# Kernel tuning notes

Measured on AMD Instinct MI355X. Metric: run time of the kernel, lower is better.

Reference implementation:

```python
import jax
import jax.numpy as jnp
from jax import lax
import numpy as np

D_MODEL = 1024
BATCH = 1
SEQ = 16384
DEPTH = 1

POOL_WIDTH = D_MODEL
POOL_GROUPS = 4
POOL_GROUP_WIDTH = POOL_WIDTH // POOL_GROUPS
POOL_WINDOWS = (2, 4, 8, 16)
GLA_HEADS = 4
GLA_KEY_WIDTH = D_MODEL // 2
GLA_VALUE_WIDTH = D_MODEL
GLA_HEAD_K = GLA_KEY_WIDTH // GLA_HEADS
GLA_HEAD_V = GLA_VALUE_WIDTH // GLA_HEADS
GLA_GATE_RANK = 16
GLA_GATE_NORMALIZER = 16.0
GLA_CHUNK = 64
RMS_EPS = 1e-6
IN_SPLITS = (POOL_WIDTH, POOL_WIDTH, GLA_KEY_WIDTH, GLA_KEY_WIDTH, GLA_VALUE_WIDTH, GLA_VALUE_WIDTH, GLA_GATE_RANK, GLA_GATE_RANK, D_MODEL, D_MODEL)
IN_WIDTH = sum(IN_SPLITS)


def rms_norm(x, g):
    xf = x.astype(jnp.float32)
    xf = xf * lax.rsqrt(jnp.mean(xf * xf, axis=-1, keepdims=True) + RMS_EPS)
    return (xf * g.astype(jnp.float32)).astype(x.dtype)


def multiscale_pool(u):
    b, s, _ = u.shape
    ug = u.reshape(b, s, POOL_GROUPS, POOL_GROUP_WIDTH).astype(jnp.float32)
    csum = jnp.concatenate([jnp.zeros_like(ug[:, :1]), jnp.cumsum(ug, axis=1)], axis=1)
    pos = jnp.arange(s)
    outs = []
    for gi, w in enumerate(POOL_WINDOWS):
        lo = jnp.clip(pos - w // 2, 0, s)
        hi = jnp.clip(pos + w // 2, 0, s)
        cs = csum[:, :, gi]
        window_sum = jnp.take(cs, hi, axis=1) - jnp.take(cs, lo, axis=1)
        count = (hi - lo).astype(jnp.float32)[None, :, None]
        outs.append(window_sum / count - ug[:, :, gi])
    return jnp.stack(outs, axis=2).astype(u.dtype)


def gla_chunked(q, k, v, log_a, include_diag):
    b, s, h, dk = q.shape
    dv = v.shape[-1]
    n = s // GLA_CHUNK
    f32 = jnp.float32
    q = q.astype(f32).reshape(b, n, GLA_CHUNK, h, dk)
    k = k.astype(f32).reshape(b, n, GLA_CHUNK, h, dk)
    v = v.astype(f32).reshape(b, n, GLA_CHUNK, h, dv)
    la = log_a.astype(f32).reshape(b, n, GLA_CHUNK, h, dk)
    cum = jnp.cumsum(la, axis=2)
    q_dec = q * jnp.exp(cum)
    k_inv = k * jnp.exp(-cum)
    k_end = k * jnp.exp(cum[:, :, -1:] - cum)
    mask = jnp.tril(jnp.ones((GLA_CHUNK, GLA_CHUNK), dtype=bool), k=0 if include_diag else -1)
    scores = jnp.einsum('bnihd,bnjhd->bnhij', q_dec, k_inv)
    scores = jnp.where(mask, scores, 0.0)
    o_intra = jnp.einsum('bnhij,bnjhv->bnihv', scores, v)
    chunk_kv = jnp.einsum('bnjhd,bnjhv->nbhdv', k_end, v)
    chunk_decay = jnp.moveaxis(jnp.exp(cum[:, :, -1]), 1, 0)

    def step(state, inp):
        d, kv = inp
        return d[..., None] * state + kv, state

    _, states = lax.scan(step, jnp.zeros((b, h, dk, dv), f32), (chunk_decay, chunk_kv))
    o_inter = jnp.einsum('bnihd,nbhdv->bnihv', q_dec, states)
    return (o_intra + o_inter).reshape(b, s, h, dv)


def setup_inputs(seed: int = 0) -> dict:
    key = jax.random.key(seed)
    ks = jax.random.split(key, 20)

    def nrm(k, shape, scale):
        return jax.random.normal(k, shape, jnp.float32) * scale

    L = DEPTH
    return {
        "x": nrm(ks[0], (BATCH, SEQ, D_MODEL), 1.0),
        "c": nrm(ks[1], (BATCH, D_MODEL), 1.0),
        "w_ada": nrm(ks[2], (L, D_MODEL, 3 * D_MODEL), 0.5 * D_MODEL ** -0.5),
        "b_ada": nrm(ks[3], (L, 3 * D_MODEL), 0.02),
        "g_pre": 1.0 + nrm(ks[4], (L, D_MODEL), 0.02),
        "g_post": 1.0 + nrm(ks[5], (L, D_MODEL), 0.02),
        "w_in": nrm(ks[6], (L, D_MODEL, IN_WIDTH), D_MODEL ** -0.5),
        "pool_w": nrm(ks[7], (L, POOL_GROUPS, POOL_GROUP_WIDTH, POOL_GROUP_WIDTH), POOL_GROUP_WIDTH ** -0.5),
        "pool_scale": 1.0 + nrm(ks[8], (L, POOL_WIDTH), 0.02),
        "gk_up_fwd": nrm(ks[9], (L, GLA_GATE_RANK, GLA_KEY_WIDTH), GLA_GATE_RANK ** -0.5),
        "gk_bias_fwd": nrm(ks[10], (L, GLA_KEY_WIDTH), 0.02),
        "gk_up_bwd": nrm(ks[11], (L, GLA_GATE_RANK, GLA_KEY_WIDTH), GLA_GATE_RANK ** -0.5),
        "gk_bias_bwd": nrm(ks[12], (L, GLA_KEY_WIDTH), 0.02),
        "gla_norm_g": 1.0 + nrm(ks[13], (L, GLA_HEAD_V), 0.02),
        "w_proj_pool": nrm(ks[14], (L, POOL_WIDTH, D_MODEL), POOL_WIDTH ** -0.5),
        "w_proj_gla": nrm(ks[15], (L, GLA_VALUE_WIDTH, D_MODEL), GLA_VALUE_WIDTH ** -0.5),
        "w_out": nrm(ks[16], (L, D_MODEL, D_MODEL), D_MODEL ** -0.5),
    }


def reference(x, c, w_ada, b_ada, g_pre, g_post, w_in, pool_w, pool_scale, gk_up_fwd, gk_bias_fwd, gk_up_bwd, gk_bias_bwd, gla_norm_g, w_proj_pool, w_proj_gla, w_out):
    b, s, _ = x.shape
    split_idx = [int(v) for v in np.cumsum(IN_SPLITS)[:-1]]
    for l in range(DEPTH):
        ada = jax.nn.silu(c) @ w_ada[l] + b_ada[l]
        shift, scale, gate = jnp.split(ada[:, None, :], 3, axis=-1)
        h = rms_norm(x, g_pre[l]) * (1.0 + scale) + shift
        proj = h @ w_in[l]
        (p_in, p_gate, q, k, v, gla_gate, lr_f, lr_b, bg_pool, bg_gla) = jnp.split(proj, split_idx, axis=-1)

        pooled = multiscale_pool(p_in)
        a = jnp.einsum('bsgc,gcd->bsgd', pooled, pool_w[l]).reshape(b, s, POOL_WIDTH) * pool_scale[l]
        y_pool = (a * jax.nn.silu(p_gate)) @ w_proj_pool[l]

        q = q.reshape(b, s, GLA_HEADS, GLA_HEAD_K) * (GLA_HEAD_K ** -0.5)
        k = k.reshape(b, s, GLA_HEADS, GLA_HEAD_K)
        v = v.reshape(b, s, GLA_HEADS, GLA_HEAD_V)
        la_f = (jax.nn.log_sigmoid((lr_f @ gk_up_fwd[l] + gk_bias_fwd[l]).astype(jnp.float32)) / GLA_GATE_NORMALIZER).reshape(b, s, GLA_HEADS, GLA_HEAD_K)
        la_b = (jax.nn.log_sigmoid((lr_b @ gk_up_bwd[l] + gk_bias_bwd[l]).astype(jnp.float32)) / GLA_GATE_NORMALIZER).reshape(b, s, GLA_HEADS, GLA_HEAD_K)
        o_f = gla_chunked(q, k, v, la_f, True)
        o_b = jnp.flip(gla_chunked(jnp.flip(q, 1), jnp.flip(k, 1), jnp.flip(v, 1), jnp.flip(la_b, 1), False), 1)
        o = rms_norm((o_f + o_b).astype(x.dtype), gla_norm_g[l]).reshape(b, s, GLA_VALUE_WIDTH)
        y_gla = (o * jax.nn.silu(gla_gate)) @ w_proj_gla[l]

        merged = jax.nn.sigmoid(bg_pool) * y_pool + jax.nn.sigmoid(bg_gla) * y_gla
        out = merged @ w_out[l]
        x = x + gate * rms_norm(out, g_post[l])
    return x
```

## Files before the change

kernel.hip:

```cpp
#include <hip/hip_runtime.h>
#include <hip/hip_cooperative_groups.h>
#include <cstdio>
#include <cstdint>
namespace cg = cooperative_groups;

#ifndef ONE_LAUNCH
#define ONE_LAUNCH 0
#endif

#define LAS __attribute__((address_space(3)))
typedef unsigned short bf16_t;
typedef short bf16x8 __attribute__((ext_vector_type(8)));
typedef float f32x4 __attribute__((ext_vector_type(4)));
typedef unsigned u32x4 __attribute__((ext_vector_type(4)));
typedef unsigned u32x2 __attribute__((ext_vector_type(2)));

constexpr int S = 16384, D = 1024, NPROJ = 7168, KW = 512, HK = 128, HV = 256, NH = 4, RANK = 16;
constexpr int CH = 64, SCN = 4, NSC = S / (CH * SCN);
constexpr float RMS_EPS = 1e-6f;
constexpr int NTHREADS = 512, NWAVES = 8;
constexpr int LDS_BYTES = 135168;

constexpr size_t MiB = 1u << 20;
constexpr size_t WS_CTL = 0, CTL_ZERO_BYTES = 128 * 1024;
constexpr size_t WS_ADA = 0, WS_ROWSQ = 16 * 1024, WS_BAR = 96 * 1024;
constexpr size_t WS_WIN = 1 * MiB;
constexpr size_t WS_WPP = 16 * MiB, WS_WPG = 18 * MiB, WS_WOUT = 20 * MiB, WS_POOLW = 22 * MiB;
constexpr size_t WS_LR = 23 * MiB;
constexpr size_t WS_LTOT = 25 * MiB;
constexpr size_t WS_PIN = 26 * MiB, WS_SPG = 58 * MiB, WS_Q = 90 * MiB, WS_K = 106 * MiB, WS_V = 122 * MiB, WS_SGG = 154 * MiB, WS_SBP = 186 * MiB, WS_SBG = 218 * MiB;
constexpr size_t WS_STATES = 26 * MiB;
constexpr size_t WS_END = 250 * MiB;

__device__ __forceinline__ unsigned cvt_pk_bf16(float lo, float hi) { unsigned r; asm volatile("v_cvt_pk_bf16_f32 %0, %1, %2" : "=v"(r) : "v"(lo), "v"(hi)); return r; }
__device__ __forceinline__ float bflo(unsigned u) { return __builtin_bit_cast(float, u << 16); }
__device__ __forceinline__ float bfhi(unsigned u) { return __builtin_bit_cast(float, u & 0xffff0000u); }
__device__ __forceinline__ float bf1(bf16_t u) { return __builtin_bit_cast(float, (unsigned)u << 16); }
__device__ __forceinline__ float sigmoidf_(float x) { return __builtin_amdgcn_rcpf(1.f + __expf(-x)); }
__device__ __forceinline__ float wave_sum(float v) {
#pragma unroll
    for (int o = 1; o < 64; o <<= 1) v += __shfl_xor(v, o);
    return v;
}

namespace pg8 {
constexpr int BM = 256, BK = 64, HALF = 128, HTB = HALF * BK * 2, NXCD = 8, WGM = 8;
__host__ __device__ __forceinline__ int lds_byte(int r, int c) { const int st = (r >> 4) * 2 + (c >> 5), rr = r & 15, cc = c & 31, ob = rr * 64 + cc * 2; return st * 1024 + (ob ^ (((ob >> 9) & 1) << 5)); }
__host__ __device__ __forceinline__ void stage_rc(int b, int& R, int& C) { const int st = b / 1024, sb = b % 1024, swz = sb ^ (((sb >> 9) & 1) << 5); R = (st >> 1) * 16 + swz / 64; C = (st & 1) * 32 + (swz % 64) / 2; }
__host__ __device__ __forceinline__ int perm32(int rho) { const int n = rho >> 4, i = rho & 15; return 8 * (i >> 2) + 4 * n + (i & 3); }

struct Unit { int pm, pn; };
struct Gemm { const bf16_t* A; const bf16_t* Bt; int M, N, K, lda, a_pn_off; };

struct StaticOrder {
    int nM, nN, nwg, G, c;
    __device__ void init(int M, int N, int G_, int c_) { nM = M / BM; nN = N / BM; nwg = nM * nN; G = G_; c = c_; }
    __device__ bool next(int i, Unit& u) const {
        const long L = (long)i * G + c; if (L >= nwg) return false;
        int wgid = (int)L; { const int q = nwg / NXCD, r = nwg % NXCD, xcd = wgid % NXCD, off = wgid / NXCD; wgid = (xcd < r ? xcd * (q + 1) : r * (q + 1) + (xcd - r) * q) + off; }
        const int nig = WGM * nN, gid = wgid / nig, fm = gid * WGM, gsz = (nM - fm) < WGM ? (nM - fm) : WGM;
        u.pm = fm + ((wgid % nig) % gsz); u.pn = (wgid % nig) / gsz; return true;
    }
};

template <class Epi>
__device__ __forceinline__ void gemm_phase(LAS unsigned char* lds, const Gemm g, const StaticOrder& S, const Epi& E) {
    const int tid = threadIdx.x, wid = __builtin_amdgcn_readfirstlane(tid >> 6), lane = tid & 63, wr = wid >> 2, wc = wid & 3, fr = lane & 15, fq = lane >> 4;
    const int K = g.K, nt = K / BK, lda = g.lda;
    unsigned voffA[2], voffB[2];
#pragma unroll
    for (int i = 0; i < 2; ++i) { int R, C; stage_rc(tid * 16 + i * 8192, R, C); const int Rb = (R & ~31) + perm32(R & 31);
        voffA[i] = (unsigned)(R * lda + C) * 2u; voffB[i] = (unsigned)(Rb * K + C) * 2u; }
    const size_t kstep = (size_t)(BK * 2);
    const size_t hstepA = (size_t)HALF * lda * 2, hstepB = (size_t)HALF * K * 2;
    const size_t tstepA = 2 * hstepA, tstepB = 2 * hstepB;
    const unsigned ldsw = (unsigned)wid * 1024u;
    const int aoff = lds_byte(wr * 64 + fr, fq * 8), boff = lds_byte(wc * 32 + fr, fq * 8);
#define PG8_SA(b, h) (((b) * 2 + (h)) * HTB)
#define PG8_SB(b, h) ((4 + (b) * 2 + (h)) * HTB)
#define PG8_STAGE(bufoff, gbase, voff) do { _Pragma("unroll") for (int _i = 0; _i < 2; ++_i) \
        __builtin_amdgcn_global_load_lds((const unsigned*)((const char*)(gbase) + (voff)[_i]), (LAS unsigned*)(lds + (bufoff) + ldsw + _i * 8192), 16, 0, 0); } while (0)
#define PG8_LDA(dst, b, h) do { _Pragma("unroll") for (int m = 0; m < 4; ++m) _Pragma("unroll") for (int k = 0; k < 2; ++k) dst[m][k] = *(const LAS bf16x8*)(lds + PG8_SA(b, h) + aoff + m * 2048 + k * 1024); } while (0)
#define PG8_LDB(dst, b, h) do { _Pragma("unroll") for (int n = 0; n < 2; ++n) _Pragma("unroll") for (int k = 0; k < 2; ++k) dst[n][k] = *(const LAS bf16x8*)(lds + PG8_SB(b, h) + boff + n * 2048 + k * 1024); } while (0)
#define PG8_MMA(ai, bj, At, Bt) do { __builtin_amdgcn_s_setprio(1); _Pragma("unroll") for (int m = 0; m < 4; ++m) _Pragma("unroll") for (int n = 0; n < 2; ++n) _Pragma("unroll") for (int k = 0; k < 2; ++k) \
        acc[ai][bj][m][n] = __builtin_amdgcn_mfma_f32_16x16x32_bf16(Bt[n][k], At[m][k], acc[ai][bj][m][n], 0, 0, 0); __builtin_amdgcn_s_setprio(0); } while (0)
#define PG8_WAIT_V(n) asm volatile("s_waitcnt vmcnt(" #n ")" ::: "memory")
#define PG8_WAIT_L(n) asm volatile("s_waitcnt lgkmcnt(" #n ")" ::: "memory")
#define PG8_BAR __builtin_amdgcn_s_barrier()
#define PG8_SCHED __builtin_amdgcn_sched_barrier(0)
    Unit cur, nxt; int ui = 0;
    if (!S.next(0, cur)) return;
    f32x4 acc[2][2][4][2];
#pragma unroll
    for (int a = 0; a < 2; ++a)
#pragma unroll
        for (int b = 0; b < 2; ++b)
#pragma unroll
            for (int m = 0; m < 4; ++m)
#pragma unroll
                for (int n = 0; n < 2; ++n) acc[a][b][m][n] = (f32x4){0.f, 0.f, 0.f, 0.f};
    bf16x8 At[4][2], B0[2][2], B1[2][2];
    const char* cA = (const char*)g.A + (size_t)cur.pm * tstepA + (size_t)cur.pn * g.a_pn_off * 2; const char* cB = (const char*)g.Bt + (size_t)cur.pn * tstepB;
    PG8_STAGE(PG8_SB(0, 0), cB, voffB); PG8_STAGE(PG8_SB(0, 1), cB + hstepB, voffB); PG8_STAGE(PG8_SA(0, 0), cA, voffA); PG8_STAGE(PG8_SA(0, 1), cA + hstepA, voffA);
    if (wr == 1) PG8_BAR;
    PG8_WAIT_V(2); PG8_BAR;
    PG8_STAGE(PG8_SB(1, 0), cB + kstep, voffB); PG8_STAGE(PG8_SA(1, 0), cA + kstep, voffA); PG8_STAGE(PG8_SB(1, 1), cB + hstepB + kstep, voffB);
    PG8_WAIT_V(6); PG8_BAR;
    for (;;) {
        const bool has_next = S.next(ui + 1, nxt);
        const char* nA = has_next ? (const char*)g.A + (size_t)nxt.pm * tstepA + (size_t)nxt.pn * g.a_pn_off * 2 : cA; const char* nB = has_next ? (const char*)g.Bt + (size_t)nxt.pn * tstepB : cB;
        for (int t = 0; t < nt; t += 2) {
            const bool last = (t == nt - 2);
            const char* a1 = cA + (size_t)(t + 1) * kstep;
            const char* a2 = last ? nA : cA + (size_t)(t + 2) * kstep; const char* b2 = last ? nB : cB + (size_t)(t + 2) * kstep;
            const char* a3 = a2 + kstep; const char* b3 = b2 + kstep;
            PG8_LDB(B0, 0, 0); PG8_LDB(B1, 0, 1); PG8_SCHED; PG8_LDA(At, 0, 0); PG8_STAGE(PG8_SA(1, 1), a1 + hstepA, voffA);
            PG8_WAIT_V(8); PG8_WAIT_L(0); PG8_BAR; PG8_MMA(0, 0, At, B0); PG8_MMA(0, 1, At, B1); PG8_BAR; PG8_SCHED;
            PG8_LDA(At, 0, 1); PG8_STAGE(PG8_SB(0, 0), b2, voffB); PG8_STAGE(PG8_SB(0, 1), b2 + hstepB, voffB); PG8_STAGE(PG8_SA(0, 0), a2, voffA);
            PG8_WAIT_V(8); PG8_WAIT_L(0); PG8_BAR; PG8_MMA(1, 0, At, B0); PG8_MMA(1, 1, At, B1); PG8_BAR; PG8_SCHED;
            PG8_LDB(B0, 1, 0); PG8_LDB(B1, 1, 1); PG8_SCHED; PG8_LDA(At, 1, 0); PG8_STAGE(PG8_SA(0, 1), a2 + hstepA, voffA);
            PG8_WAIT_V(8); PG8_WAIT_L(0); PG8_BAR; PG8_MMA(0, 0, At, B0); PG8_MMA(0, 1, At, B1); PG8_BAR; PG8_SCHED;
            PG8_LDA(At, 1, 1); PG8_STAGE(PG8_SB(1, 0), b3, voffB); PG8_STAGE(PG8_SB(1, 1), b3 + hstepB, voffB); PG8_STAGE(PG8_SA(1, 0), a3, voffA);
            PG8_WAIT_V(8); PG8_WAIT_L(0); PG8_BAR; PG8_MMA(1, 0, At, B0); PG8_MMA(1, 1, At, B1); PG8_BAR; PG8_SCHED;
        }
        if (wr == 0) PG8_BAR;
        E(acc, cur, wr, wc, fr, fq);
        if (!has_next) break;
#pragma unroll
        for (int a = 0; a < 2; ++a)
#pragma unroll
            for (int b = 0; b < 2; ++b)
#pragma unroll
                for (int m = 0; m < 4; ++m)
#pragma unroll
                    for (int n = 0; n < 2; ++n) acc[a][b][m][n] = (f32x4){0.f, 0.f, 0.f, 0.f};
        cur = nxt; cA = nA; cB = nB; ++ui;
        if (wr == 1) PG8_BAR;
    }
    PG8_WAIT_V(0);
    PG8_BAR;
#undef PG8_SA
#undef PG8_SB
#undef PG8_STAGE
#undef PG8_LDA
#undef PG8_LDB
#undef PG8_MMA
#undef PG8_WAIT_V
#undef PG8_WAIT_L
#undef PG8_BAR
#undef PG8_SCHED
}

__device__ __forceinline__ u32x4 pack8(f32x4 v0, f32x4 v1) { u32x4 w; w.x = cvt_pk_bf16(v0[0], v0[1]); w.y = cvt_pk_bf16(v0[2], v0[3]); w.z = cvt_pk_bf16(v1[0], v1[1]); w.w = cvt_pk_bf16(v1[2], v1[3]); return w; }
__device__ __forceinline__ void unpack8(u32x4 w, f32x4& v0, f32x4& v1) { v0 = (f32x4){bflo(w.x), bfhi(w.x), bflo(w.y), bfhi(w.y)}; v1 = (f32x4){bflo(w.z), bfhi(w.z), bflo(w.w), bfhi(w.w)}; }

struct EpiProj {
    unsigned char* ws;
    __device__ __forceinline__ void operator()(const f32x4 (&acc)[2][2][4][2], const Unit& u, int wr, int wc, int fr, int fq) const {
        const int t = u.pn; size_t off; int pitch, colt, act; float sc = 1.f;
        if (t < 4)       { off = WS_PIN; pitch = D;  colt = t * 256;        act = 0; }
        else if (t < 8)  { off = WS_SPG; pitch = D;  colt = (t - 4) * 256;  act = 1; }
        else if (t < 10) { off = WS_Q;   pitch = KW; colt = (t - 8) * 256;  act = 0; sc = 0.08838834764831845f; }
        else if (t < 12) { off = WS_K;   pitch = KW; colt = (t - 10) * 256; act = 0; }
        else if (t < 16) { off = WS_V;   pitch = D;  colt = (t - 12) * 256; act = 0; }
        else if (t < 20) { off = WS_SGG; pitch = D;  colt = (t - 16) * 256; act = 1; }
        else if (t < 24) { off = WS_SBP; pitch = D;  colt = (t - 20) * 256; act = 2; }
        else             { off = WS_SBG; pitch = D;  colt = (t - 24) * 256; act = 2; }
        bf16_t* base = (bf16_t*)(ws + off);
        const int row0 = u.pm * BM + wr * 64 + fr, col0 = colt + wc * 32 + 8 * fq;
#pragma unroll
        for (int ai = 0; ai < 2; ++ai)
#pragma unroll
            for (int m = 0; m < 4; ++m) { bf16_t* rowp = base + (size_t)(row0 + ai * HALF + m * 16) * pitch + col0;
#pragma unroll
                for (int bj = 0; bj < 2; ++bj) { f32x4 v0 = acc[ai][bj][m][0], v1 = acc[ai][bj][m][1];
                    if (act == 1) {
#pragma unroll
                        for (int e = 0; e < 4; ++e) { v0[e] = v0[e] * sigmoidf_(v0[e]); v1[e] = v1[e] * sigmoidf_(v1[e]); }
                    } else if (act == 2) {
#pragma unroll
                        for (int e = 0; e < 4; ++e) { v0[e] = sigmoidf_(v0[e]); v1[e] = sigmoidf_(v1[e]); }
                    } else { v0 = v0 * sc; v1 = v1 * sc; }
                    *(u32x4*)(rowp + bj * HALF) = pack8(v0, v1); } }
    }
};
struct EpiPool {
    const bf16_t* spg; bf16_t* a2; const float* pscale;
    __device__ __forceinline__ void operator()(const f32x4 (&acc)[2][2][4][2], const Unit& u, int wr, int wc, int fr, int fq) const {
        const int row0 = u.pm * BM + wr * 64 + fr, col0 = u.pn * BM + wc * 32 + 8 * fq;
        f32x4 ps[2][2];
#pragma unroll
        for (int bj = 0; bj < 2; ++bj) { ps[bj][0] = *(const f32x4*)(pscale + col0 + bj * HALF); ps[bj][1] = *(const f32x4*)(pscale + col0 + bj * HALF + 4); }
#pragma unroll
        for (int ai = 0; ai < 2; ++ai)
#pragma unroll
            for (int m = 0; m < 4; ++m) { const size_t ro = (size_t)(row0 + ai * HALF + m * 16) * D + col0;
#pragma unroll
                for (int bj = 0; bj < 2; ++bj) { f32x4 g0, g1; unpack8(*(const u32x4*)(spg + ro + bj * HALF), g0, g1);
                    f32x4 v0 = acc[ai][bj][m][0] * ps[bj][0] * g0, v1 = acc[ai][bj][m][1] * ps[bj][1] * g1;
                    *(u32x4*)(a2 + ro + bj * HALF) = pack8(v0, v1); } }
    }
};
struct EpiYPool {
    bf16_t* sbp;
    __device__ __forceinline__ void operator()(const f32x4 (&acc)[2][2][4][2], const Unit& u, int wr, int wc, int fr, int fq) const {
        const int row0 = u.pm * BM + wr * 64 + fr, col0 = u.pn * BM + wc * 32 + 8 * fq;
#pragma unroll
        for (int ai = 0; ai < 2; ++ai)
#pragma unroll
            for (int m = 0; m < 4; ++m) { const size_t ro = (size_t)(row0 + ai * HALF + m * 16) * D + col0;
#pragma unroll
                for (int bj = 0; bj < 2; ++bj) { f32x4 g0, g1; unpack8(*(const u32x4*)(sbp + ro + bj * HALF), g0, g1);
                    *(u32x4*)(sbp + ro + bj * HALF) = pack8(acc[ai][bj][m][0] * g0, acc[ai][bj][m][1] * g1); } }
    }
};
struct EpiYGla {
    const bf16_t* sbp; bf16_t* sbg;
    __device__ __forceinline__ void operator()(const f32x4 (&acc)[2][2][4][2], const Unit& u, int wr, int wc, int fr, int fq) const {
        const int row0 = u.pm * BM + wr * 64 + fr, col0 = u.pn * BM + wc * 32 + 8 * fq;
#pragma unroll
        for (int ai = 0; ai < 2; ++ai)
#pragma unroll
            for (int m = 0; m < 4; ++m) { const size_t ro = (size_t)(row0 + ai * HALF + m * 16) * D + col0;
#pragma unroll
                for (int bj = 0; bj < 2; ++bj) { f32x4 g0, g1, p0, p1; unpack8(*(const u32x4*)(sbg + ro + bj * HALF), g0, g1); unpack8(*(const u32x4*)(sbp + ro + bj * HALF), p0, p1);
                    *(u32x4*)(sbg + ro + bj * HALF) = pack8(p0 + acc[ai][bj][m][0] * g0, p1 + acc[ai][bj][m][1] * g1); } }
    }
};
struct EpiOut {
    float* out; float* rowsq;
    __device__ __forceinline__ void operator()(const f32x4 (&acc)[2][2][4][2], const Unit& u, int wr, int wc, int fr, int fq) const {
        const int row0 = u.pm * BM + wr * 64 + fr, col0 = u.pn * BM + wc * 32 + 8 * fq;
#pragma unroll
        for (int ai = 0; ai < 2; ++ai)
#pragma unroll
            for (int m = 0; m < 4; ++m) { const int row = row0 + ai * HALF + m * 16; float* rowp = out + (size_t)row * D + col0; float ss = 0.f;
#pragma unroll
                for (int bj = 0; bj < 2; ++bj) { const f32x4 v0 = acc[ai][bj][m][0], v1 = acc[ai][bj][m][1];
                    *(f32x4*)(rowp + bj * HALF) = v0; *(f32x4*)(rowp + bj * HALF + 4) = v1;
                    ss += (v0[0] * v0[0] + v0[1] * v0[1]) + (v0[2] * v0[2] + v0[3] * v0[3]) + (v1[0] * v1[0] + v1[1] * v1[1]) + (v1[2] * v1[2] + v1[3] * v1[3]); }
                ss += __shfl_xor(ss, 16); ss += __shfl_xor(ss, 32);
                if (fq == 0) atomicAdd(rowsq + row, ss); }
    }
};
}

__device__ __forceinline__ void transpose_item(const float* W, int K, int N, bf16_t* WT, int k0, int n0, int drow, LAS float* scr, int lane) {
#pragma unroll 8
    for (int i = 0; i < 32; ++i) { const int kk = 2 * i + (lane >> 5); scr[kk * 33 + (lane & 31)] = W[(size_t)(k0 + kk) * N + n0 + (lane & 31)]; }
    asm volatile("s_waitcnt lgkmcnt(0)" ::: "memory");
    const int c = lane & 7;
#pragma unroll
    for (int j = 0; j < 4; ++j) { const int n = (lane >> 3) + 8 * j; const LAS float* s = scr + (8 * c) * 33 + n;
        u32x4 o; o.x = cvt_pk_bf16(s[0 * 33], s[1 * 33]); o.y = cvt_pk_bf16(s[2 * 33], s[3 * 33]); o.z = cvt_pk_bf16(s[4 * 33], s[5 * 33]); o.w = cvt_pk_bf16(s[6 * 33], s[7 * 33]);
        *(u32x4*)(WT + (size_t)(drow + n) * K + k0 + 8 * c) = o; }
    asm volatile("s_waitcnt lgkmcnt(0)" ::: "memory");
}

constexpr int P_QD = 272, P_T = 144;
constexpr int L_QD = 0, L_KI = L_QD + 64 * P_QD, L_KET = L_KI + 64 * P_QD, L_VT = L_KET + 128 * P_T, L_SC = L_VT + 256 * P_T, L_DEC = L_SC + 64 * P_T,
              L_SEG = L_DEC + 512, L_LR = L_SEG + 2048, L_RS = L_LR + 8192, L_UP = L_RS + 2048, L_GLA_END = L_UP + 8192;
static_assert(L_GLA_END <= LDS_BYTES, "GLA LDS map");

template <bool NEED_O>
__device__ __forceinline__ void gla_chunk(LAS unsigned char* lds, const int tid_in, const int row0, const int h, const int dir,
        const bf16_t* __restrict__ Qb, const bf16_t* __restrict__ Kb, const bf16_t* __restrict__ Vb, const float* __restrict__ LR,
        const float bias, f32x4 (&St)[8][2], float& ltot,
        float* OF, bf16_t* SGG, const float* __restrict__ gnorm) {
    int tid = tid_in; asm volatile("" : "+v"(tid));
    const int w = __builtin_amdgcn_readfirstlane(tid >> 6);
    const int d = tid & 127, seg = tid >> 7;
    __syncthreads();
    ((LAS f32x4*)(lds + L_LR))[tid] = ((const f32x4*)(LR + (size_t)row0 * 32))[tid];
    {
        const int dv = tid & 255, half = tid >> 8;
        const bf16_t* vp = Vb + (size_t)(row0 + half * 32) * D + h * HV + dv;
        unsigned pk[16];
#pragma unroll
        for (int r = 0; r < 16; ++r) { const unsigned lo = vp[(size_t)(2 * r) * D], hi = vp[(size_t)(2 * r + 1) * D]; pk[r] = lo | (hi << 16); }
        LAS unsigned char* vt = lds + L_VT + dv * P_T + half * 64;
#pragma unroll
        for (int q = 0; q < 4; ++q) *(LAS u32x4*)(vt + q * 16) = (u32x4){pk[4 * q], pk[4 * q + 1], pk[4 * q + 2], pk[4 * q + 3]};
    }
    __syncthreads();
    float arr[16];
    {
        const LAS float* upl = (const LAS float*)(lds + L_UP) + d;
        float up[16];
#pragma unroll
        for (int m = 0; m < 16; ++m) up[m] = upl[m * 128];
        const LAS f32x4* lp = (const LAS f32x4*)(lds + L_LR + (seg * 16 * 32 + dir * 16) * 4);
#pragma unroll
        for (int r = 0; r < 16; ++r) {
            float z = bias;
#pragma unroll
            for (int q = 0; q < 4; ++q) { const f32x4 l4 = lp[r * 8 + q]; z += l4[0] * up[4 * q] + l4[1] * up[4 * q + 1] + l4[2] * up[4 * q + 2] + l4[3] * up[4 * q + 3]; }
            arr[r] = (fminf(z, 0.f) - __logf(1.f + __expf(-fabsf(z)))) * (1.f / 16.f);
        }
    }
    if (dir == 0) {
#pragma unroll
        for (int r = 1; r < 16; ++r) arr[r] += arr[r - 1];
    } else {
#pragma unroll
        for (int r = 14; r >= 0; --r) arr[r] += arr[r + 1];
    }
    ((LAS float*)(lds + L_SEG))[seg * 128 + d] = (dir == 0) ? arr[15] : arr[0];
    __syncthreads();
    float tot, off;
    {
        const LAS float* sg = (const LAS float*)(lds + L_SEG);
        const float s0 = sg[d], s1 = sg[128 + d], s2 = sg[256 + d], s3 = sg[384 + d];
        tot = (s0 + s1) + (s2 + s3);
        if (dir == 0) off = (seg > 0 ? s0 : 0.f) + (seg > 1 ? s1 : 0.f) + (seg > 2 ? s2 : 0.f);
        else          off = (seg < 1 ? s1 : 0.f) + (seg < 2 ? s2 : 0.f) + (seg < 3 ? s3 : 0.f);
        if (seg == 0) { ((LAS float*)(lds + L_DEC))[d] = __expf(tot); ltot += tot; }
    }
    {
        unsigned kep[8];
        const bf16_t* kp = Kb + (size_t)(row0 + seg * 16) * KW + h * HK + d;
        const bf16_t* qp = Qb + (size_t)(row0 + seg * 16) * KW + h * HK + d;
        LAS unsigned char* qd = lds + L_QD + (seg * 16) * P_QD + d * 2;
#pragma unroll
        for (int r2 = 0; r2 < 8; ++r2) {
            float ke2[2];
#pragma unroll
            for (int e = 0; e < 2; ++e) { const int r = 2 * r2 + e; const float cum = arr[r] + off; const float kf = bf1(kp[(size_t)r * KW]);
                ke2[e] = kf * __expf(tot - cum);
                if (NEED_O) { const float qf = bf1(qp[(size_t)r * KW]);
                    *(LAS bf16_t*)(qd + r * P_QD) = (bf16_t)(cvt_pk_bf16(qf * __expf(cum), 0.f) & 0xffffu);
                    *(LAS bf16_t*)(qd + (L_KI - L_QD) + r * P_QD) = (bf16_t)(cvt_pk_bf16(kf * __expf(-cum), 0.f) & 0xffffu); } }
            kep[r2] = cvt_pk_bf16(ke2[0], ke2[1]);
        }
        LAS unsigned char* kt = lds + L_KET + d * P_T + seg * 32;
        *(LAS u32x4*)(kt) = (u32x4){kep[0], kep[1], kep[2], kep[3]}; *(LAS u32x4*)(kt + 16) = (u32x4){kep[4], kep[5], kep[6], kep[7]};
    }
    __syncthreads();
    asm volatile("" : "+v"(tid));
    const int fr = tid & 15, fq = (tid & 63) >> 4;
    if (NEED_O) {
        {
            const int it = w >> 1, jt0 = (w & 1) * 2;
            f32x4 p[2] = {(f32x4){0.f, 0.f, 0.f, 0.f}, (f32x4){0.f, 0.f, 0.f, 0.f}};
            const LAS unsigned char* qb_ = lds + L_QD + fr * P_QD + fq * 16 + it * 16 * P_QD;
            const LAS unsigned char* kb_ = lds + L_KI + fr * P_QD + fq * 16 + jt0 * 16 * P_QD;
#pragma unroll
            for (int ks = 0; ks < 4; ++ks) {
                const bf16x8 qf = *(const LAS bf16x8*)(qb_ + ks * 64);
#pragma unroll
                for (int t = 0; t < 2; ++t) { const bf16x8 kf = *(const LAS bf16x8*)(kb_ + t * 16 * P_QD + ks * 64);
                    p[t] = __builtin_amdgcn_mfma_f32_16x16x32_bf16(kf, qf, p[t], 0, 0, 0); } }
            LAS unsigned char* sw = lds + L_SC + (it * 16 + fr) * P_T + (jt0 * 16 + fq * 4) * 2;
#pragma unroll
            for (int t = 0; t < 2; ++t) { const int i = it * 16 + fr, jb = (jt0 + t) * 16 + fq * 4; float v[4];
#pragma unroll
                for (int jj = 0; jj < 4; ++jj) { const int j = jb + jj; const bool keep = (dir == 0) ? (j <= i) : (j > i); v[jj] = keep ? p[t][jj] : 0.f; }
                *(LAS u32x2*)(sw + t * 32) = (u32x2){cvt_pk_bf16(v[0], v[1]), cvt_pk_bf16(v[2], v[3])}; }
        }
        __syncthreads();
        f32x4 o[4][2];
#pragma unroll
        for (int a = 0; a < 4; ++a) { o[a][0] = (f32x4){0.f, 0.f, 0.f, 0.f}; o[a][1] = (f32x4){0.f, 0.f, 0.f, 0.f}; }
        {
            const LAS unsigned char* vb_ = lds + L_VT + ((2 * w) * 16 + fr) * P_T + fq * 16;
            const LAS unsigned char* sb_ = lds + L_SC + fr * P_T + fq * 16;
#pragma unroll
            for (int ks = 0; ks < 2; ++ks) { bf16x8 vf[2];
#pragma unroll
                for (int bb = 0; bb < 2; ++bb) vf[bb] = *(const LAS bf16x8*)(vb_ + bb * 16 * P_T + ks * 64);
#pragma unroll
                for (int a = 0; a < 4; ++a) { const bf16x8 sf = *(const LAS bf16x8*)(sb_ + a * 16 * P_T + ks * 64);
#pragma unroll
                    for (int bb = 0; bb < 2; ++bb) o[a][bb] = __builtin_amdgcn_mfma_f32_16x16x32_bf16(sf, vf[bb], o[a][bb], 0, 0, 0); } }
            const LAS unsigned char* qa_ = lds + L_QD + fr * P_QD + fq * 8;
#pragma unroll
            for (int p = 0; p < 4; ++p) { bf16x8 sb[2];
#pragma unroll
                for (int bb = 0; bb < 2; ++bb) { const f32x4 s0 = St[2 * p][bb], s1 = St[2 * p + 1][bb];
                    const u32x4 pk = (u32x4){cvt_pk_bf16(s0[0], s0[1]), cvt_pk_bf16(s0[2], s0[3]), cvt_pk_bf16(s1[0], s1[1]), cvt_pk_bf16(s1[2], s1[3])};
                    sb[bb] = __builtin_bit_cast(bf16x8, pk); }
#pragma unroll
                for (int a = 0; a < 4; ++a) {
                    const u32x2 lo = *(const LAS u32x2*)(qa_ + a * 16 * P_QD + p * 64), hi = *(const LAS u32x2*)(qa_ + a * 16 * P_QD + p * 64 + 32);
                    const bf16x8 qa = __builtin_bit_cast(bf16x8, (u32x4){lo.x, lo.y, hi.x, hi.y});
#pragma unroll
                    for (int bb = 0; bb < 2; ++bb) o[a][bb] = __builtin_amdgcn_mfma_f32_16x16x32_bf16(qa, sb[bb], o[a][bb], 0, 0, 0); }
                __builtin_amdgcn_sched_barrier(0); }
        }
        {
        float* ofp = OF + (size_t)row0 * D + h * HV; bf16_t* sgp = SGG + (size_t)row0 * D + h * HV;
        const unsigned vo = (unsigned)((fq * 4) * D + (2 * w) * 16 + fr);
        if (dir == 0) {
#pragma unroll
            for (int a = 0; a < 4; ++a) {
#pragma unroll
                for (int bb = 0; bb < 2; ++bb)
#pragma unroll
                    for (int jj = 0; jj < 4; ++jj) ofp[vo + (unsigned)((a * 16 + jj) * D + bb * 16)] = o[a][bb][jj];
                __builtin_amdgcn_sched_barrier(0); }
        } else {
            float ss[4][4];
#pragma unroll
            for (int a = 0; a < 4; ++a) {
#pragma unroll
                for (int jj = 0; jj < 4; ++jj) { float s = 0.f;
#pragma unroll
                    for (int bb = 0; bb < 2; ++bb) { o[a][bb][jj] += ofp[vo + (unsigned)((a * 16 + jj) * D + bb * 16)]; s += o[a][bb][jj] * o[a][bb][jj]; }
                    s += __shfl_xor(s, 1); s += __shfl_xor(s, 2); s += __shfl_xor(s, 4); s += __shfl_xor(s, 8); ss[a][jj] = s; }
                __builtin_amdgcn_sched_barrier(0); }
            if (fr == 0) {
#pragma unroll
                for (int a = 0; a < 4; ++a) *(LAS f32x4*)(lds + L_RS + (w * 64 + a * 16 + fq * 4) * 4) = (f32x4){ss[a][0], ss[a][1], ss[a][2], ss[a][3]};
            }
            __syncthreads();
            float gn[2];
#pragma unroll
            for (int bb = 0; bb < 2; ++bb) gn[bb] = gnorm[(2 * w + bb) * 16 + fr];
#pragma unroll
            for (int a = 0; a < 4; ++a) { f32x4 t4 = (f32x4){0.f, 0.f, 0.f, 0.f};
#pragma unroll
                for (int ww = 0; ww < 8; ++ww) t4 += *(const LAS f32x4*)(lds + L_RS + (ww * 64 + a * 16 + fq * 4) * 4);
#pragma unroll
                for (int jj = 0; jj < 4; ++jj) { const float rstd = __builtin_amdgcn_rsqf(t4[jj] * (1.f / HV) + RMS_EPS);
#pragma unroll
                    for (int bb = 0; bb < 2; ++bb) { const unsigned idx = vo + (unsigned)((a * 16 + jj) * D + bb * 16);
                        const float gate = bf1(sgp[idx]);
                        sgp[idx] = (bf16_t)(cvt_pk_bf16(o[a][bb][jj] * rstd * gn[bb] * gate, 0.f) & 0xffffu); } }
                __builtin_amdgcn_sched_barrier(0); }
        }
        }
    }
    {
        const LAS unsigned char* dp = lds + L_DEC + fq * 16;
#pragma unroll
        for (int a = 0; a < 8; ++a) { const f32x4 dc = *(const LAS f32x4*)(dp + a * 64); St[a][0] *= dc; St[a][1] *= dc; }
        const LAS unsigned char* vb_ = lds + L_VT + ((2 * w) * 16 + fr) * P_T + fq * 16;
        const LAS unsigned char* kb_ = lds + L_KET + fr * P_T + fq * 16;
#pragma unroll
        for (int ks = 0; ks < 2; ++ks) { bf16x8 vf[2];
#pragma unroll
            for (int bb = 0; bb < 2; ++bb) vf[bb] = *(const LAS bf16x8*)(vb_ + bb * 16 * P_T + ks * 64);
#pragma unroll
            for (int a = 0; a < 8; ++a) { const bf16x8 kf = *(const LAS bf16x8*)(kb_ + a * 16 * P_T + ks * 64);
#pragma unroll
                for (int bb = 0; bb < 2; ++bb) St[a][bb] = __builtin_amdgcn_mfma_f32_16x16x32_bf16(kf, vf[bb], St[a][bb], 0, 0, 0); } }
    }
}

struct Args { const float* in[17]; float* out; unsigned char* ws; int ph_lo, ph_hi; };

__global__ void __launch_bounds__(NTHREADS, 2) fwd_kernel(Args args) {
    extern __shared__ __attribute__((aligned(16))) unsigned char lds_raw[];
    LAS unsigned char* lds = (LAS unsigned char*)lds_raw;
    cg::grid_group grid = cg::this_grid();
    const int tid = threadIdx.x, lane = tid & 63, wave = __builtin_amdgcn_readfirstlane(tid >> 6);
    const int G = gridDim.x, bid = blockIdx.x;
    const int gw = bid * NWAVES + wave, NGW = G * NWAVES;
    typedef const __attribute__((address_space(4))) unsigned char* kptr_t;
#define KP_DECL kptr_t kp = (kptr_t)__builtin_amdgcn_kernarg_segment_ptr(); asm volatile("" : "+s"(kp)); unsigned char* ws = *(unsigned char* const __attribute__((address_space(4)))*)(kp + 144); (void)ws
#define KIN(i) (*(const float* const __attribute__((address_space(4)))*)(kp + 8 * (i)))
#define KOUT (*(float* const __attribute__((address_space(4)))*)(kp + 136))
    int lo, hi; { kptr_t kp0 = (kptr_t)__builtin_amdgcn_kernarg_segment_ptr(); lo = *(const int __attribute__((address_space(4)))*)(kp0 + 152); hi = *(const int __attribute__((address_space(4)))*)(kp0 + 156); }
#ifndef PHMASK
#define PHMASK 0x7ff
#endif
#define IN(k) (((PHMASK >> (k)) & 1) && lo <= (k) && (k) < hi)
#define SEAM(k) do { if (IN(k) && IN((k) + 1)) { if ((k) == 0) grid.sync(); else { \
        __builtin_amdgcn_fence(__ATOMIC_RELEASE, "agent"); __syncthreads(); \
        if (threadIdx.x == 0) { unsigned* ctr = (unsigned*)(*(unsigned char* const __attribute__((address_space(4)))*)((kptr_t)__builtin_amdgcn_kernarg_segment_ptr() + 144) + WS_BAR); \
            __hip_atomic_fetch_add(ctr, 1u, __ATOMIC_RELEASE, __HIP_MEMORY_SCOPE_AGENT); const unsigned target = (unsigned)(k) * gridDim.x; \
            while (__hip_atomic_load(ctr, __ATOMIC_ACQUIRE, __HIP_MEMORY_SCOPE_AGENT) < target) __builtin_amdgcn_s_sleep(4); } \
        __syncthreads(); __builtin_amdgcn_fence(__ATOMIC_ACQUIRE, "agent"); } } } while (0)

    if (IN(0)) {
        KP_DECL; const float* cvec = KIN(1); const float* w_ada = KIN(2); const float* w_in = KIN(6); const float* pool_w = KIN(7); const float* w_pp = KIN(14); const float* w_pg = KIN(15); const float* w_out = KIN(16);
        float* adaacc = (float*)(ws + WS_ADA); bf16_t* WIN = (bf16_t*)(ws + WS_WIN); bf16_t* WPP = (bf16_t*)(ws + WS_WPP); bf16_t* WPG = (bf16_t*)(ws + WS_WPG); bf16_t* WOUT = (bf16_t*)(ws + WS_WOUT); bf16_t* POOLW = (bf16_t*)(ws + WS_POOLW);
        for (int it = gw; it < 48 * 16; it += NGW) { const int nc = it % 48, ksl = it / 48; const int n = nc * 64 + lane; float s = 0.f;
#pragma unroll 8
            for (int kk = 0; kk < 64; ++kk) { const int k = ksl * 64 + kk; const float cv = cvec[k]; s += cv * sigmoidf_(cv) * w_ada[(size_t)k * (3 * D) + n]; }
            atomicAdd(adaacc + n, s); }
        LAS float* scr = (LAS float*)(lds + wave * 16384);
        constexpr int I_IN = 16 * 225, I_SQ = 16 * 32, I_PW = 4 * 8;
        constexpr int NIT = I_IN + 3 * I_SQ + 4 * I_PW;
        for (int it = gw; it < NIT; it += NGW) { int r = it;
            if (r < I_IN) { const int kb = r / 225, nb = r % 225; const int drow = nb < 160 ? nb * 32 : (nb == 160 ? NPROJ : (nb - 1) * 32);
                transpose_item(w_in, D, 7200, WIN, kb * 64, nb * 32, drow - 0, scr, lane); continue; } r -= I_IN;
            if (r < 3 * I_SQ) { const int which = r / I_SQ, rr = r % I_SQ; const int kb = rr / 32, nb = rr % 32;
                const float* W = which == 0 ? w_pp : (which == 1 ? w_pg : w_out); bf16_t* WT = which == 0 ? WPP : (which == 1 ? WPG : WOUT);
                transpose_item(W, D, D, WT, kb * 64, nb * 32, nb * 32, scr, lane); continue; } r -= 3 * I_SQ;
            { const int gI = r / I_PW, rr = r % I_PW; const int kb = rr / 8, nb = rr % 8;
              transpose_item(pool_w + (size_t)gI * 65536, 256, 256, POOLW, kb * 64, nb * 32, gI * 256 + nb * 32, scr, lane); }
        }
    }
    SEAM(0);

    if (IN(1)) {
        KP_DECL; const float* x = KIN(0); const float* b_ada = KIN(3); const float* g_pre = KIN(4); const float* adaacc = (const float*)(ws + WS_ADA); const bf16_t* WIN = (const bf16_t*)(ws + WS_WIN); float* LR = (float*)(ws + WS_LR); bf16_t* H = (bf16_t*)KOUT;
        constexpr int HS_PITCH = 2064;
        constexpr int L_HS = 0, L_RED = 16 * HS_PITCH;
        f32x4 gs[4], sh[4];
#pragma unroll
        for (int j = 0; j < 4; ++j) { const int c0 = 4 * lane + 256 * j;
            const f32x4 shv = *(const f32x4*)(adaacc + c0) + *(const f32x4*)(b_ada + c0);
            const f32x4 scv = *(const f32x4*)(adaacc + D + c0) + *(const f32x4*)(b_ada + D + c0);
            gs[j] = *(const f32x4*)(g_pre + c0) * (scv + 1.f); sh[j] = shv; }
        const int fr = lane & 15, fq = lane >> 4;
        bf16x8 bfr[2][4];
#pragma unroll
        for (int nt = 0; nt < 2; ++nt)
#pragma unroll
            for (int kk = 0; kk < 4; ++kk) bfr[nt][kk] = *(const bf16x8*)(WIN + (size_t)(NPROJ + nt * 16 + fr) * D + (4 * wave + kk) * 32 + fq * 8);
        for (int grp = bid; grp < S / 16; grp += G) {
#pragma unroll
            for (int rr = 0; rr < 2; ++rr) { const int rl = 2 * wave + rr; const size_t row = (size_t)grp * 16 + rl;
                const f32x4* xr = (const f32x4*)(x + row * D) + lane; f32x4 v[4]; float s = 0.f;
#pragma unroll
                for (int j = 0; j < 4; ++j) { v[j] = xr[64 * j]; s += (v[j][0] * v[j][0] + v[j][1] * v[j][1]) + (v[j][2] * v[j][2] + v[j][3] * v[j][3]); }
                const float rstd = __builtin_amdgcn_rsqf(wave_sum(s) * (1.f / D) + RMS_EPS);
#pragma unroll
                for (int j = 0; j < 4; ++j) { const f32x4 hv = v[j] * rstd * gs[j] + sh[j]; const u32x2 pk = (u32x2){cvt_pk_bf16(hv[0], hv[1]), cvt_pk_bf16(hv[2], hv[3])};
                    *(u32x2*)(H + row * D + 4 * lane + 256 * j) = pk; *(LAS u32x2*)(lds + L_HS + rl * HS_PITCH + (4 * lane + 256 * j) * 2) = pk; } }
            __syncthreads();
            f32x4 pa[2] = {(f32x4){0.f, 0.f, 0.f, 0.f}, (f32x4){0.f, 0.f, 0.f, 0.f}};
#pragma unroll
            for (int kk = 0; kk < 4; ++kk) { const bf16x8 af = *(const LAS bf16x8*)(lds + L_HS + fr * HS_PITCH + ((4 * wave + kk) * 32 + fq * 8) * 2);
                pa[0] = __builtin_amdgcn_mfma_f32_16x16x32_bf16(af, bfr[0][kk], pa[0], 0, 0, 0); pa[1] = __builtin_amdgcn_mfma_f32_16x16x32_bf16(af, bfr[1][kk], pa[1], 0, 0, 0); }
            *(LAS f32x4*)(lds + L_RED + ((wave * 2 + 0) * 64 + lane) * 16) = pa[0]; *(LAS f32x4*)(lds + L_RED + ((wave * 2 + 1) * 64 + lane) * 16) = pa[1];
            __syncthreads();
            { const int nt = tid >> 8, ll = (tid >> 2) & 63, jj = tid & 3; float s = 0.f;
#pragma unroll
              for (int ww = 0; ww < 8; ++ww) s += *(const LAS float*)(lds + L_RED + ((ww * 2 + nt) * 64 + ll) * 16 + jj * 4);
              LR[((size_t)grp * 16 + (ll >> 4) * 4 + jj) * 32 + nt * 16 + (ll & 15)] = s; }
        }
        __syncthreads();
    }
    SEAM(1);

    if (IN(2)) {
        KP_DECL; const bf16_t* H = (const bf16_t*)KOUT; const bf16_t* WIN = (const bf16_t*)(ws + WS_WIN);
        pg8::Gemm g{H, WIN, S, NPROJ, D, D, 0}; pg8::StaticOrder so; so.init(S, NPROJ, G, bid);
        pg8::EpiProj E{ws};
        pg8::gemm_phase<pg8::EpiProj>(lds, g, so, E);
    }
    SEAM(2);

    if (IN(3)) {
        KP_DECL; const bf16_t* PIN = (const bf16_t*)(ws + WS_PIN); bf16_t* POOLED = (bf16_t*)KOUT;
        for (int it = bid * NTHREADS + tid; it < (S / 16) * 128; it += G * NTHREADS) { const int cc = it & 127, rb = it >> 7; const int r0 = rb * 16, c0 = cc * 8; const int hw = 1 << (c0 >> 8);
            float sum[8];
#pragma unroll
            for (int e = 0; e < 8; ++e) sum[e] = 0.f;
            for (int r = r0 - hw; r < r0 + hw; ++r) if (r >= 0 && r < S) { f32x4 a, b; pg8::unpack8(*(const u32x4*)(PIN + (size_t)r * D + c0), a, b);
#pragma unroll
                for (int e = 0; e < 4; ++e) { sum[e] += a[e]; sum[4 + e] += b[e]; } }
            for (int s = r0; s < r0 + 16; ++s) { const int lo_ = max(s - hw, 0), hi_ = min(s + hw, S); const float inv = 1.f / (float)(hi_ - lo_);
                f32x4 a, b; pg8::unpack8(*(const u32x4*)(PIN + (size_t)s * D + c0), a, b); f32x4 o0, o1;
#pragma unroll
                for (int e = 0; e < 4; ++e) { o0[e] = sum[e] * inv - a[e]; o1[e] = sum[4 + e] * inv - b[e]; }
                *(u32x4*)(POOLED + (size_t)s * D + c0) = pg8::pack8(o0, o1);
                if (s + hw < S) { pg8::unpack8(*(const u32x4*)(PIN + (size_t)(s + hw) * D + c0), a, b);
#pragma unroll
                    for (int e = 0; e < 4; ++e) { sum[e] += a[e]; sum[4 + e] += b[e]; } }
                if (s - hw >= 0) { pg8::unpack8(*(const u32x4*)(PIN + (size_t)(s - hw) * D + c0), a, b);
#pragma unroll
                    for (int e = 0; e < 4; ++e) { sum[e] -= a[e]; sum[4 + e] -= b[e]; } } }
        }
    }
    SEAM(3);

    if (IN(4)) {
        KP_DECL; const float* pool_scale = KIN(8); const bf16_t* POOLED = (const bf16_t*)KOUT; bf16_t* A2 = (bf16_t*)((unsigned char*)KOUT + 32 * MiB); const bf16_t* POOLW = (const bf16_t*)(ws + WS_POOLW); const bf16_t* SPG = (const bf16_t*)(ws + WS_SPG);
        pg8::Gemm g{POOLED, POOLW, S, D, 256, D, 256}; pg8::StaticOrder so; so.init(S, D, G, bid);
        pg8::EpiPool E{SPG, A2, pool_scale};
        pg8::gemm_phase<pg8::EpiPool>(lds, g, so, E);
    }
    SEAM(4);

    if (IN(5)) {
        KP_DECL; const float* gk_up_f = KIN(9); const float* gk_bias_f = KIN(10); const float* gk_up_b = KIN(11); const float* gk_bias_b = KIN(12);
        const bf16_t* A2 = (const bf16_t*)((unsigned char*)KOUT + 32 * MiB); const bf16_t* WPP = (const bf16_t*)(ws + WS_WPP); bf16_t* SBP = (bf16_t*)(ws + WS_SBP);
        const bf16_t* Qb = (const bf16_t*)(ws + WS_Q); const bf16_t* Kb = (const bf16_t*)(ws + WS_K); const bf16_t* Vb = (const bf16_t*)(ws + WS_V); const float* LR = (const float*)(ws + WS_LR); float* LTOT = (float*)(ws + WS_LTOT); float* STATES = (float*)(ws + WS_STATES);
        { pg8::Gemm g{A2, WPP, S, D, D, D, 0}; pg8::StaticOrder so; so.init(S, D, G, bid);
          pg8::EpiYPool E{SBP};
          pg8::gemm_phase<pg8::EpiYPool>(lds, g, so, E); }
        for (int item = bid; item < NSC * NH * 2; item += G) { const int dir = item & 1, h = (item >> 1) & 3, sc = item >> 3;
            int tl = tid; asm volatile("" : "+v"(tl));
            const int d = tl & 127; const float* upp = dir ? gk_up_b : gk_up_f; const float* bp = dir ? gk_bias_b : gk_bias_f;
            __syncthreads();
#pragma unroll
            for (int m = 0; m < 4; ++m) ((LAS float*)(lds + L_UP))[(m * 4 + (tl >> 7)) * 128 + d] = upp[(m * 4 + (tl >> 7)) * KW + h * HK + d];
            const float bias = bp[h * HK + d];
            f32x4 St[8][2];
#pragma unroll
            for (int a = 0; a < 8; ++a) { St[a][0] = (f32x4){0.f, 0.f, 0.f, 0.f}; St[a][1] = (f32x4){0.f, 0.f, 0.f, 0.f}; }
            float ltot = 0.f;
            for (int cc = 0; cc < SCN; ++cc) { const int c = dir ? (SCN - 1 - cc) : cc; const int row0 = (sc * SCN + c) * CH;
                gla_chunk<false>(lds, tl, row0, h, dir, Qb, Kb, Vb, LR, bias, St, ltot, nullptr, nullptr, nullptr); }
            float* sp = STATES + ((size_t)(dir * NSC + sc) * NH + h) * (HK * HV);
            const int fr = tl & 15, fq = (tl & 63) >> 4; const unsigned so = (unsigned)((fq * 4) * HV + (2 * wave) * 16 + fr);
#pragma unroll
            for (int a = 0; a < 8; ++a) { unsigned soa = so + (unsigned)(a * 16 * HV); asm volatile("" : "+v"(soa));
#pragma unroll
                for (int bb = 0; bb < 2; ++bb)
#pragma unroll
                    for (int jj = 0; jj < 4; ++jj) sp[soa + (unsigned)(jj * HV + bb * 16)] = St[a][bb][jj];
                __builtin_amdgcn_sched_barrier(0); }
            if (tl < 128) LTOT[((size_t)(dir * NSC + sc) * NH + h) * HK + tl] = ltot;
        }
    }
    SEAM(5);

    if (IN(6)) {
        KP_DECL; const float* LTOT = (const float*)(ws + WS_LTOT); float* STATES = (float*)(ws + WS_STATES);
        for (int e = bid * NTHREADS + tid; e < 2 * NH * HK * HV; e += G * NTHREADS) { const int dir = e / (NH * HK * HV), rem = e % (NH * HK * HV), h = rem / (HK * HV), idx = rem % (HK * HV), dk = idx / HV;
            float carry = 0.f;
            for (int i = 0; i < NSC; ++i) { const int sc = dir ? (NSC - 1 - i) : i; const size_t o = ((size_t)(dir * NSC + sc) * NH + h);
                float* p = STATES + o * (HK * HV) + idx; const float t = *p; *p = carry; carry = __expf(LTOT[o * HK + dk]) * carry + t; }
        }
    }
    SEAM(6);

    if (IN(7)) {
        KP_DECL; const float* gk_up_f = KIN(9); const float* gk_bias_f = KIN(10); const float* gk_up_b = KIN(11); const float* gk_bias_b = KIN(12); const float* gla_norm_g = KIN(13);
        const bf16_t* Qb = (const bf16_t*)(ws + WS_Q); const bf16_t* Kb = (const bf16_t*)(ws + WS_K); const bf16_t* Vb = (const bf16_t*)(ws + WS_V); const float* LR = (const float*)(ws + WS_LR); const float* STATES = (const float*)(ws + WS_STATES);
        bf16_t* SGG = (bf16_t*)(ws + WS_SGG); float* OF = KOUT;
// ... 83 lines not shown
```

Baseline: 1.002 ms.

## Switch to single cooperative launch with hierarchical per-XCD grid barrier

Sets ONE_LAUNCH by default so all phases run in one persistent launch. The flat global atomic-counter barrier between phases is replaced by a two-level barrier: blocks first count per XCD, then one representative per XCD joins a top-level barrier, using generation counters and spin timeouts. This is meant to cut launch overhead and cross-die atomic contention at phase seams, at the cost of LDS scratch for barrier state and timeout logic that could break out of a barrier early.

```diff
diff --git a/kernel.hip b/kernel.hip
--- a/kernel.hip
+++ b/kernel.hip
@@ -5,7 +5,7 @@
 namespace cg = cooperative_groups;
 
 #ifndef ONE_LAUNCH
-#define ONE_LAUNCH 0
+#define ONE_LAUNCH 1
 #endif
 
 #define LAS __attribute__((address_space(3)))
@@ -260,7 +260,7 @@
 constexpr int P_QD = 272, P_T = 144;
 constexpr int L_QD = 0, L_KI = L_QD + 64 * P_QD, L_KET = L_KI + 64 * P_QD, L_VT = L_KET + 128 * P_T, L_SC = L_VT + 256 * P_T, L_DEC = L_SC + 64 * P_T,
               L_SEG = L_DEC + 512, L_LR = L_SEG + 2048, L_RS = L_LR + 8192, L_UP = L_RS + 2048, L_GLA_END = L_UP + 8192;
-static_assert(L_GLA_END <= LDS_BYTES, "GLA LDS map");
+static_assert(L_GLA_END <= LDS_BYTES - 64, "GLA LDS map");
 
 template <bool NEED_O>
 __device__ __forceinline__ void gla_chunk(LAS unsigned char* lds, const int tid_in, const int row0, const int h, const int dir,
@@ -445,6 +445,61 @@
 #pragma unroll
                 for (int bb = 0; bb < 2; ++bb) St[a][bb] = __builtin_amdgcn_mfma_f32_16x16x32_bf16(kf, vf[bb], St[a][bb], 0, 0, 0); } }
     }
+}
+
+#define XB_TMO      128
+#define XB_XCNT(j)  (256  + 64 * (j))
+#define XB_XSUB(j)  (1280 + 64 * (j))
+#define XB_XGEN(j)  (2304 + 64 * (j))
+#define XB_TOP      3328
+#define XB_TOPGEN   3392
+#define XCD_BAR_WORDS 3456
+#define XB_SPIN_CAP (1u << 18)
+__device__ __forceinline__ unsigned xb_ld(unsigned* p)              { return __hip_atomic_load(p, __ATOMIC_RELAXED, __HIP_MEMORY_SCOPE_AGENT); }
+__device__ __forceinline__ unsigned xb_add(unsigned* p, unsigned v) { return __hip_atomic_fetch_add(p, v, __ATOMIC_RELAXED, __HIP_MEMORY_SCOPE_AGENT); }
+__device__ __forceinline__ unsigned xb_xcc_id() { return (unsigned)__builtin_amdgcn_s_getreg((3 << 11) | 20) & 0xFu; }
+#define XB_SPIN(cond, bar) do { unsigned _sp = 0; while (cond) { __builtin_amdgcn_s_sleep(1); \
+    if ((++_sp & 255u) == 0u) { if (xb_ld(&(bar)[XB_TMO])) break; if (_sp > XB_SPIN_CAP) { atomicAdd(&(bar)[XB_TMO], 1u); break; } } } } while (0)
+__device__ __forceinline__ void xcd_barrier_complete(unsigned* bar, unsigned x, unsigned& nloc, unsigned& nx) {
+    const unsigned G = gridDim.x;
+    unsigned sum, cnt, mine, sp = 0u;
+    for (;;) {
+        sum = 0u; cnt = 0u; mine = 0u;
+#pragma unroll
+        for (unsigned j = 0; j < 16; ++j) { const unsigned c = xb_ld(&bar[XB_XCNT(j)]); sum += c; cnt += (c > 0u) ? 1u : 0u; mine = (j == x) ? c : mine; }
+        if (sum == G) break;
+        __builtin_amdgcn_s_sleep(1);
+        if ((++sp & 255u) == 0u) { if (xb_ld(&bar[XB_TMO])) break; if (sp > XB_SPIN_CAP) { atomicAdd(&bar[XB_TMO], 1u); break; } }
+    }
+    nloc = mine > 0u ? mine : 1u; nx = cnt > 0u ? cnt : 1u;
+}
+__device__ __forceinline__ void xcd_barrier(unsigned* bar, volatile LAS unsigned* st) {
+    asm volatile("s_waitcnt vmcnt(0)" ::: "memory");
+    __syncthreads();
+    if (threadIdx.x == 0) {
+        const unsigned x = xb_xcc_id();
+        __builtin_amdgcn_s_waitcnt(0);
+        unsigned nloc = st[0], nx = st[1];
+        if (nloc == 0u) { xcd_barrier_complete(bar, x, nloc, nx); st[0] = nloc; st[1] = nx; }
+        const unsigned old = xb_add(&bar[XB_XSUB(x)], 1u);
+        const unsigned gen = old / nloc;
+        if (old + 1u == (gen + 1u) * nloc) {
+            __builtin_amdgcn_fence(__ATOMIC_RELEASE, "agent");
+            asm volatile("s_waitcnt vmcnt(0)" ::: "memory");
+            const unsigned og = xb_add(&bar[XB_TOP], 1u);
+            const unsigned tg = og / nx;
+            if (og + 1u == (tg + 1u) * nx) xb_add(&bar[XB_TOPGEN], 1u);
+            else XB_SPIN(xb_ld(&bar[XB_TOPGEN]) == tg, bar);
+            __builtin_amdgcn_fence(__ATOMIC_ACQUIRE, "agent");
+            xb_add(&bar[XB_XGEN(x)], 1u);
+            asm volatile("s_waitcnt vmcnt(0)" ::: "memory");
+        } else {
+            XB_SPIN(xb_ld(&bar[XB_XGEN(x)]) == gen, bar);
+            __builtin_amdgcn_fence(__ATOMIC_ACQUIRE, "agent");
+            asm volatile("s_waitcnt vmcnt(0)" ::: "memory");
+        }
+    }
+    __syncthreads();
 }
 
 struct Args { const float* in[17]; float* out; unsigned char* ws; int ph_lo, ph_hi; };
@@ -465,12 +520,13 @@
 #define PHMASK 0x7ff
 #endif
 #define IN(k) (((PHMASK >> (k)) & 1) && lo <= (k) && (k) < hi)
+    volatile LAS unsigned* bst = (volatile LAS unsigned*)(lds + LDS_BYTES - 64);
+    if (threadIdx.x == 0) { bst[0] = 0u; bst[1] = 0u;
+        if (hi - lo > 1) { unsigned* bar0 = (unsigned*)(*(unsigned char* const __attribute__((address_space(4)))*)((kptr_t)__builtin_amdgcn_kernarg_segment_ptr() + 144) + WS_BAR); (void)xb_add(&bar0[XB_XCNT(xb_xcc_id())], 1u); } }
+    __syncthreads();
 #define SEAM(k) do { if (IN(k) && IN((k) + 1)) { if ((k) == 0) grid.sync(); else { \
-        __builtin_amdgcn_fence(__ATOMIC_RELEASE, "agent"); __syncthreads(); \
-        if (threadIdx.x == 0) { unsigned* ctr = (unsigned*)(*(unsigned char* const __attribute__((address_space(4)))*)((kptr_t)__builtin_amdgcn_kernarg_segment_ptr() + 144) + WS_BAR); \
-            __hip_atomic_fetch_add(ctr, 1u, __ATOMIC_RELEASE, __HIP_MEMORY_SCOPE_AGENT); const unsigned target = (unsigned)(k) * gridDim.x; \
-            while (__hip_atomic_load(ctr, __ATOMIC_ACQUIRE, __HIP_MEMORY_SCOPE_AGENT) < target) __builtin_amdgcn_s_sleep(4); } \
-        __syncthreads(); __builtin_amdgcn_fence(__ATOMIC_ACQUIRE, "agent"); } } } while (0)
+        unsigned* bar_ = (unsigned*)(*(unsigned char* const __attribute__((address_space(4)))*)((kptr_t)__builtin_amdgcn_kernarg_segment_ptr() + 144) + WS_BAR); \
+        xcd_barrier(bar_, bst); } } } while (0)
 
     if (IN(0)) {
         KP_DECL; const float* cvec = KIN(1); const float* w_ada = KIN(2); const float* w_in = KIN(6); const float* pool_w = KIN(7); const float* w_pp = KIN(14); const float* w_pg = KIN(15); const float* w_out = KIN(16);
```

New measurement: 871.4 us. -13.1%, faster.
